# Kernel tuning notes

Measured on AMD Instinct MI355X. Metric: run time of the kernel, lower is better.

## Reference

```python
import math
import jax, jax.numpy as jnp
from jax import lax

D_MODEL = 1024
BATCH = 16
SEQ = 256
DEPTH = 2
DEC_BATCH = 8
DEC_SEQ = 4096
PAST_LEN = 512

GRID_W = 64
N_EVEN = (DEPTH + 1) // 2
N_ODD = DEPTH // 2
CHUNK = 128
Q_BLOCK = 128
EPS = 1e-6
ROPE_BASE = 10000.0
A_HEADS = 4
A_QK = 64
A_V = 2 * A_QK
A_QKW = A_HEADS * 2 * A_QK
A_WIDTH = A_HEADS * A_V
N_FREQ = A_QK // 4
B_GROUPS = 4
B_CH = 128
B_WIDTH = B_GROUPS * B_CH
MIX0 = A_WIDTH + B_WIDTH
IN0 = 2 * A_QKW + A_WIDTH + 2 * B_WIDTH
C_HEADS = 4
C_INNER = D_MODEL
C_HD = C_INNER // C_HEADS
IN1 = 2 * C_INNER + 4 * C_HEADS
D_FF = ((8 * D_MODEL // 3 + 127) // 128) * 128
N_MOD = 6


def _rmsnorm(x, w):
    xf = x.astype(jnp.float32)
    y = xf * lax.rsqrt(jnp.mean(xf * xf, axis=-1, keepdims=True) + EPS)
    return (y * w.astype(jnp.float32)).astype(x.dtype)


def _ada(cond, w, b):
    mod = jax.nn.silu(cond) @ w + b
    return jnp.split(mod[..., None, :], N_MOD, axis=-1)


def _modulate(x, w, shift, scale):
    return _rmsnorm(x, w) * (1 + scale) + shift


def _dwconv3(x, w, b):
    xp = jnp.pad(x, ((0, 0), (1, 1), (0, 0)))
    return xp[:, :-2] * w[0] + xp[:, 1:-1] * w[1] + xp[:, 2:] * w[2] + b


def _axial_rope_tables(length):
    n_rows = length // GRID_W
    rows = jnp.repeat(jnp.arange(n_rows, dtype=jnp.float32), GRID_W)
    cols = jnp.tile(jnp.arange(GRID_W, dtype=jnp.float32), n_rows)
    inv = ROPE_BASE ** (-jnp.arange(N_FREQ, dtype=jnp.float32) / N_FREQ)
    ang = jnp.stack([rows[:, None] * inv, cols[:, None] * inv], axis=1)
    return jnp.cos(ang), jnp.sin(ang)


def _rope(x, cos, sin):
    xs = x.reshape(*x.shape[:-1], 2, 2, N_FREQ)
    x1, x2 = xs[..., 0, :], xs[..., 1, :]
    c = cos.reshape(cos.shape[0], 1, 1, 2, N_FREQ).astype(x.dtype)
    s = sin.reshape(sin.shape[0], 1, 1, 2, N_FREQ).astype(x.dtype)
    out = jnp.stack([x1 * c - x2 * s, x2 * c + x1 * s], axis=-2)
    return out.reshape(x.shape)


def _diff_attention(q, k, v, lam):
    Bn, Lq = q.shape[:2]
    nb = Lq // Q_BLOCK
    qb = jnp.moveaxis(q.reshape(Bn, nb, Q_BLOCK, *q.shape[2:]), 1, 0)
    scale = A_QK ** -0.5

    def block(qi):
        s = jnp.einsum('bqhmd,bkhmd->mbhqk', qi, k).astype(jnp.float32) * scale
        p = jax.nn.softmax(s, axis=-1)
        w = (p[0] - lam * p[1]).astype(v.dtype)
        return jnp.einsum('bhqk,bkhe->bqhe', w, v)

    out = lax.map(block, qb)
    return jnp.moveaxis(out, 0, 1).reshape(Bn, Lq, A_HEADS, A_V)


def _chunk_gmlp(u, v, norm_w, w_s, b_s):
    Bn, L, _ = u.shape
    vc = _rmsnorm(v, norm_w).reshape(Bn, L // CHUNK, CHUNK, B_GROUPS, B_CH)
    s = jnp.einsum('gts,bnsgc->bntgc', w_s, vc) + b_s.T[:, :, None]
    return u * s.reshape(Bn, L, B_WIDTH)


def _even_mixer(h, layer_idx, w_in, lq1, lk1, lq2, lk2, subln_w, gn_w, w_s, b_s, w_out,
                rope=None, ctx_k=None, ctx_v=None):
    Bn, L, _ = h.shape
    z = h @ w_in
    q, k, v, gu, gv = jnp.split(z, [A_QKW, 2 * A_QKW, 2 * A_QKW + A_WIDTH,
                                    2 * A_QKW + A_WIDTH + B_WIDTH], axis=-1)
    q = q.reshape(Bn, L, A_HEADS, 2, A_QK)
    k = k.reshape(Bn, L, A_HEADS, 2, A_QK)
    v = v.reshape(Bn, L, A_HEADS, A_V)
    k_own, v_own = k, v
    if rope is not None:
        q = _rope(q, *rope)
        k = jnp.concatenate([ctx_k.reshape(Bn, -1, A_HEADS, 2, A_QK).astype(k.dtype),
                             _rope(k, *rope)], axis=1)
        v = jnp.concatenate([ctx_v.astype(v.dtype), v], axis=1)
    lam_init = 0.8 - 0.6 * math.exp(-0.3 * layer_idx)
    f32 = jnp.float32
    lam = (jnp.exp(jnp.sum(lq1.astype(f32) * lk1.astype(f32)))
           - jnp.exp(jnp.sum(lq2.astype(f32) * lk2.astype(f32))) + lam_init)
    a = _diff_attention(q, k, v, lam)
    a = (_rmsnorm(a, subln_w) * (1 - lam_init)).reshape(Bn, L, A_WIDTH)
    g = _chunk_gmlp(jax.nn.gelu(gu), jax.nn.gelu(gv), gn_w, w_s, b_s)
    y = jnp.concatenate([a, g], axis=-1) @ w_out
    return y, k_own.reshape(Bn, L, A_HEADS, 2 * A_QK), v_own


def _mlstm_scan(q, k, v, li, lf, C0, n0, m0):
    Bn, H, L, _ = q.shape
    nc = L // CHUNK

    def chunks(t):
        return jnp.moveaxis(t.reshape(Bn, H, nc, CHUNK, *t.shape[3:]), 2, 0)

    lower = jnp.tril(jnp.ones((CHUNK, CHUNK), dtype=bool))

    def step(carry, xs):
        C, n, m = carry
        qc, kc, vc, ic, fc = xs
        b = jnp.cumsum(fc, axis=-1)
        a_inter = b + m[..., None]
        d = jnp.where(lower, b[..., :, None] - b[..., None, :] + ic[..., None, :], -jnp.inf)
        m_t = jnp.maximum(a_inter, jnp.max(d, axis=-1))
        w_inter = jnp.exp(a_inter - m_t)
        s = jnp.einsum('bhtd,bhsd->bhts', qc, kc) * jnp.exp(d - m_t[..., None])
        num = (jnp.einsum('bhts,bhse->bhte', s, vc)
               + w_inter[..., None] * jnp.einsum('bhtd,bhde->bhte', qc, C))
        den = jnp.sum(s, axis=-1) + w_inter * jnp.einsum('bhtd,bhd->bht', qc, n)
        h = num / jnp.maximum(jnp.abs(den), jnp.exp(-m_t))[..., None]
        b_end = b[..., -1]
        g = b_end[..., None] - b + ic
        m_new = jnp.maximum(b_end + m, jnp.max(g, axis=-1))
        decay = jnp.exp(b_end + m - m_new)
        ws = jnp.exp(g - m_new[..., None])
        C_new = decay[..., None, None] * C + jnp.einsum('bhs,bhsd,bhse->bhde', ws, kc, vc)
        n_new = decay[..., None] * n + jnp.einsum('bhs,bhsd->bhd', ws, kc)
        return (C_new, n_new, m_new), h

    (C, n, m), hs = lax.scan(step, (C0, n0, m0),
                             (chunks(q), chunks(k), chunks(v), chunks(li), chunks(lf)))
    return jnp.moveaxis(hs, 0, 2).reshape(Bn, H, L, -1), C, n, m


def _mlstm_bidir(q, k, v, gates, init_f, init_b):
    rev = lambda t: jnp.flip(t, axis=2)
    h_f, C_f, n_f, m_f = _mlstm_scan(q, k, v, gates[0], jax.nn.log_sigmoid(gates[1]), *init_f)
    h_b, C_b, n_b, m_b = _mlstm_scan(rev(q), rev(k), rev(v), rev(gates[2]),
                                     rev(jax.nn.log_sigmoid(gates[3])), *init_b)
    return h_f + rev(h_b), (C_f, n_f, m_f), (C_b, n_b, m_b)


def _odd_mixer(h, init_f, init_b, w_in, b_g, cw, cb, wq, wk, wv, hn_w, skip, w_out):
    Bn, L, _ = h.shape
    f32 = jnp.float32
    z = h @ w_in
    xm, og, g = jnp.split(z, [C_INNER, 2 * C_INNER], axis=-1)
    xc = jax.nn.silu(_dwconv3(xm, cw, cb))
    heads = lambda t: t.reshape(Bn, L, C_HEADS, C_HD)
    q = jnp.einsum('blhd,hde->bhle', heads(xc), wq).astype(f32)
    k = (jnp.einsum('blhd,hde->bhle', heads(xc), wk) * C_HD ** -0.5).astype(f32)
    v = jnp.einsum('blhd,hde->bhle', heads(xm), wv).astype(f32)
    gates = (g + b_g).astype(f32).reshape(Bn, L, 4, C_HEADS).transpose(2, 0, 3, 1)
    hsum, st_f, st_b = _mlstm_bidir(q, k, v, gates, init_f, init_b)
    hsum = hsum.transpose(0, 2, 1, 3).astype(h.dtype)
    hn = _rmsnorm(hsum, hn_w.reshape(C_HEADS, C_HD)).reshape(Bn, L, C_INNER)
    y = jax.nn.sigmoid(og) * (hn + skip * xc)
    return y @ w_out, st_f, st_b


def _conv_ffn(h, w_up, cw, cb, w_down):
    a, g = jnp.split(h @ w_up, 2, axis=-1)
    return (jax.nn.gelu(_dwconv3(a, cw, cb)) * g) @ w_down


def setup_inputs(seed: int = 0) -> dict:
    key = jax.random.key(seed)
    ks = jax.random.split(key, 48)
    nrm = lambda k, shape, scale: scale * jax.random.normal(k, shape, jnp.float32)
    gain = lambda k, shape: 1.0 + 0.05 * jax.random.normal(k, shape, jnp.float32)
    d = D_MODEL
    f_bias = jnp.broadcast_to(jnp.linspace(3.0, 6.0, C_HEADS, dtype=jnp.float32), (N_ODD, C_HEADS))
    b_gates = jnp.concatenate([
        nrm(ks[20], (N_ODD, C_HEADS), 0.1),
        f_bias + nrm(ks[21], (N_ODD, C_HEADS), 0.01),
        nrm(ks[22], (N_ODD, C_HEADS), 0.1),
        f_bias + nrm(ks[23], (N_ODD, C_HEADS), 0.01)], axis=-1)
    return {
        'x_prompt': nrm(ks[0], (BATCH, SEQ, d), 1.0),
        'x_sample': nrm(ks[1], (DEC_BATCH, DEC_SEQ, d), 1.0),
        'cache_k': nrm(ks[2], (DEC_BATCH, N_EVEN, PAST_LEN, A_HEADS, 2 * A_QK), 1.0),
        'cache_v': nrm(ks[3], (DEC_BATCH, N_EVEN, PAST_LEN, A_HEADS, A_V), 1.0),
        'state_C': nrm(ks[4], (DEC_BATCH, N_ODD, 2, C_HEADS, C_HD, C_HD), 0.05),
        'state_n': nrm(ks[5], (DEC_BATCH, N_ODD, 2, C_HEADS, C_HD), 0.05),
        'state_m': nrm(ks[6], (DEC_BATCH, N_ODD, 2, C_HEADS), 0.5),
        'c': nrm(ks[7], (DEC_BATCH, d), 1.0),
        'c_ctx': nrm(ks[8], (d,), 1.0),
        'w_mod': nrm(ks[9], (DEPTH, d, N_MOD * d), 0.5 * d ** -0.5),
        'b_mod': nrm(ks[10], (DEPTH, N_MOD * d), 0.02),
        'norm1_w': gain(ks[11], (DEPTH, d)),
        'norm2_w': gain(ks[12], (DEPTH, d)),
        'w_in0': nrm(ks[13], (N_EVEN, d, IN0), d ** -0.5),
        'lam_q1': nrm(ks[14], (N_EVEN, A_QK), 0.1),
        'lam_k1': nrm(ks[15], (N_EVEN, A_QK), 0.1),
        'lam_q2': nrm(ks[16], (N_EVEN, A_QK), 0.1),
        'lam_k2': nrm(ks[17], (N_EVEN, A_QK), 0.1),
        'subln_w': gain(ks[18], (N_EVEN, A_V)),
        'gate_norm_w': gain(ks[19], (N_EVEN, B_WIDTH)),
        'w_spatial': nrm(ks[24], (N_EVEN, B_GROUPS, CHUNK, CHUNK), CHUNK ** -0.5),
        'b_spatial': 1.0 + nrm(ks[25], (N_EVEN, B_GROUPS, CHUNK), 0.02),
        'w_out0': nrm(ks[26], (N_EVEN, MIX0, d), MIX0 ** -0.5),
        'w_in1': nrm(ks[27], (N_ODD, d, IN1), d ** -0.5),
        'b_gates': b_gates,
        'mconv_w': nrm(ks[28], (N_ODD, 3, C_INNER), 0.5),
        'mconv_b': nrm(ks[29], (N_ODD, C_INNER), 0.02),
        'w_q': nrm(ks[30], (N_ODD, C_HEADS, C_HD, C_HD), C_HD ** -0.5),
        'w_k': nrm(ks[31], (N_ODD, C_HEADS, C_HD, C_HD), C_HD ** -0.5),
        'w_v': nrm(ks[32], (N_ODD, C_HEADS, C_HD, C_HD), C_HD ** -0.5),
        'head_norm_w': gain(ks[33], (N_ODD, C_INNER)),
        'skip_w': gain(ks[34], (N_ODD, C_INNER)),
        'w_out1': nrm(ks[35], (N_ODD, C_INNER, d), C_INNER ** -0.5),
        'w_up': nrm(ks[36], (DEPTH, d, 2 * D_FF), d ** -0.5),
        'fconv_w': nrm(ks[37], (DEPTH, 3, D_FF), 0.5),
        'fconv_b': nrm(ks[38], (DEPTH, D_FF), 0.02),
        'w_down': nrm(ks[39], (DEPTH, D_FF, d), D_FF ** -0.5),
        'final_norm_w': gain(ks[40], (d,)),
    }


def reference(x_prompt, x_sample, cache_k, cache_v, state_C, state_n, state_m, c, c_ctx,
              w_mod, b_mod, norm1_w, norm2_w,
              w_in0, lam_q1, lam_k1, lam_q2, lam_k2, subln_w, gate_norm_w, w_spatial, b_spatial, w_out0,
              w_in1, b_gates, mconv_w, mconv_b, w_q, w_k, w_v, head_norm_w, skip_w, w_out1,
# ... rest of the reference not shown
```

## Files before the change

kernel.hip:

```cpp
#include <hip/hip_runtime.h>
#include <hip/hip_cooperative_groups.h>
#include <cstdio>
#include <cstdint>
namespace cg = cooperative_groups;

#ifndef MK_PER_PHASE
#define MK_PER_PHASE 0
#endif

#define DI __device__ __forceinline__
#define LAS __attribute__((address_space(3)))
typedef unsigned short bf16_t;
typedef short bf16x8 __attribute__((ext_vector_type(8)));
typedef short s16x4 __attribute__((ext_vector_type(4)));
typedef float f32x2 __attribute__((ext_vector_type(2)));
typedef float f32x4 __attribute__((ext_vector_type(4)));
typedef float f32x16 __attribute__((ext_vector_type(16)));
typedef unsigned u32x2 __attribute__((ext_vector_type(2)));
typedef unsigned u32x4 __attribute__((ext_vector_type(4)));
typedef __bf16 bf16x2_t __attribute__((ext_vector_type(2)));

constexpr int D = 1024, T_CTX = 4096, T_SMP = 32768, T_ALL = 36864, SEQ_C = 256, SEQ_S = 4096, PAST = 512, LKS = 4608;
constexpr int DFF = 2816, NIN0 = 2560, NIN1P = 2304, NIN1 = 2064;
constexpr float EPS = 1e-6f;
// ... 17 lines not shown
constexpr size_t WS_END = 512 * MiB;
constexpr size_t WS_H = WS_S0;
constexpr size_t WS_Q = WS_S1, WS_KS = WS_S1 + 36 * MiB;
constexpr size_t WS_VS = WS_S2, WS_GU = WS_S2 + 36 * MiB;
constexpr size_t WS_GV = WS_S3, WS_KC = WS_S3 + 36 * MiB, WS_VC = WS_S3 + 40 * MiB;
constexpr size_t WS_MIX = WS_S4;
constexpr size_t WS_ASCR = WS_S5;
constexpr size_t WS_UBUF = 73 * MiB, WS_EDGE = 271 * MiB;
constexpr size_t WS_WUP = 469 * MiB, WS_WDOWN = 480 * MiB;
constexpr size_t WS_WIN0 = 486 * MiB, WS_WOUT0 = 491 * MiB;
constexpr size_t WS_XC = WS_S0, WS_XM = WS_S1, WS_HF = WS_S1, WS_OG = WS_S2, WS_Q1 = WS_S3, WS_Y1 = WS_S3, WS_K1 = WS_S4, WS_V1 = WS_S5, WS_HB = WS_S6;
constexpr size_t WS_WIN1 = 493 * MiB, WS_WQKV1 = 498 * MiB;
constexpr size_t WS_WUP1 = WS_S4, WS_WDOWN1 = WS_S4 + 11 * MiB;
static_assert(WS_S6 + SLOT == 505 * MiB && WS_WOUT1 + 2 * MiB <= WS_MOD && WS_GATES + (size_t)T_ALL * 64 <= WS_WOUT1 && WS_RSQC + 147456 <= WS_ZERO_BYTES && WS_BIAS + (size_t)(BIAS_UP1 + 9 * 5632) * 4 <= WS_END && WS_MOD + 442368 <= WS_ROPE, "ws map");
static_assert(WS_UBUF + (size_t)T_ALL * DFF * 2 == WS_EDGE && WS_EDGE + (size_t)144 * 6 * DFF * 4 <= WS_WUP && WS_WOUT0 + 2 * MiB <= WS_S6 + SLOT && WS_WIN0 >= WS_S6, "ws map 2");
static_assert(WS_WQKV1 + 3 * MiB / 2 <= WS_S6 + SLOT && WS_WIN1 >= WS_WOUT0 + 2 * MiB && WS_WDOWN1 + 6 * MiB <= WS_S5 && WS_WUP1 >= WS_EDGE + 10 * MiB, "ws map 3");

constexpr size_t OUT_Y = 0, OUT_CK = (size_t)T_ALL * D, OUT_CV = OUT_CK + 2097152, OUT_SC = OUT_CV + 2097152, OUT_SN = OUT_SC + 8388608, OUT_SM = OUT_SN + 32768;

constexpr int LDS_BYTES = 163840;
constexpr int MISC_OFF = 163840 - 256;

struct Params { const float* in[38]; float* out; unsigned char* ws; int ph_lo, ph_hi, never, pad; };
enum { I_XP = 0, I_XS, I_CK, I_CV, I_SC, I_SN, I_SM, I_C, I_CCTX, I_WMOD, I_BMOD, I_N1W, I_N2W, I_WIN0, I_LQ1, I_LK1, I_LQ2, I_LK2, I_SUBLN, I_GNW, I_WSP, I_BSP, I_WOUT0,
       I_WIN1, I_BG, I_MCW, I_MCB, I_WQ, I_WK, I_WV, I_HNW, I_SKIP, I_WOUT1, I_WUP, I_FCW, I_FCB, I_WDOWN, I_FNW };

DI unsigned cvtpk(float lo, float hi) { f32x2 v = {lo, hi}; bf16x2_t b = __builtin_convertvector(v, bf16x2_t); return __builtin_bit_cast(unsigned, b); }
DI float bf2f(unsigned short b) { return __uint_as_float(((unsigned)b) << 16); }
DI float bflo(unsigned w) { return __uint_as_float(w << 16); }
DI float bfhi(unsigned w) { return __uint_as_float(w & 0xffff0000u); }
DI float silu_f(float x) { return x * __builtin_amdgcn_rcpf(1.f + __builtin_amdgcn_exp2f(-1.4426950408889634f * x)); }
DI float sigmoid_f(float x) { return __builtin_amdgcn_rcpf(1.f + __builtin_amdgcn_exp2f(-1.4426950408889634f * x)); }
DI float gelu_f(float x) { const float t = x * x; const float u = x * (-2.302208198482644f - 0.10294324276f * t); return x * __builtin_amdgcn_rcpf(1.f + __builtin_amdgcn_exp2f(u)); }
DI f32x2 gelu_gate2(f32x2 x, f32x2 g) {
    const f32x2 t = x * x, u = x * (t * -0.10294324276f + -2.302208198482644f);
    f32x2 e; e.x = __builtin_amdgcn_exp2f(u.x); e.y = __builtin_amdgcn_exp2f(u.y);
    const f32x2 d = e + 1.f; f32x2 r; r.x = __builtin_amdgcn_rcpf(d.x); r.y = __builtin_amdgcn_rcpf(d.y);
    return (x * g) * r;
}
DI f32x4 gelu4(const f32x4& v) {
    const f32x2 a = {v[0], v[1]}, b = {v[2], v[3]};
    const f32x2 ta = a * a, tb = b * b, ua = a * (ta * -0.10294324276f + -2.302208198482644f), ub = b * (tb * -0.10294324276f + -2.302208198482644f);
    f32x2 ea, eb; ea.x = __builtin_amdgcn_exp2f(ua.x); ea.y = __builtin_amdgcn_exp2f(ua.y); eb.x = __builtin_amdgcn_exp2f(ub.x); eb.y = __builtin_amdgcn_exp2f(ub.y);
    const f32x2 da = ea + 1.f, db = eb + 1.f; f32x2 ra, rb; ra.x = __builtin_amdgcn_rcpf(da.x); ra.y = __builtin_amdgcn_rcpf(da.y); rb.x = __builtin_amdgcn_rcpf(db.x); rb.y = __builtin_amdgcn_rcpf(db.y);
    const f32x2 ya = a * ra, yb = b * rb; return (f32x4){ya.x, ya.y, yb.x, yb.y};
}
DI f32x4 sigmoid4(const f32x4& v) {
    const f32x2 a = {v[0], v[1]}, b = {v[2], v[3]}, ua = a * -1.4426950408889634f, ub = b * -1.4426950408889634f;
    f32x2 ea, eb; ea.x = __builtin_amdgcn_exp2f(ua.x); ea.y = __builtin_amdgcn_exp2f(ua.y); eb.x = __builtin_amdgcn_exp2f(ub.x); eb.y = __builtin_amdgcn_exp2f(ub.y);
    const f32x2 da = ea + 1.f, db = eb + 1.f;
    return (f32x4){__builtin_amdgcn_rcpf(da.x), __builtin_amdgcn_rcpf(da.y), __builtin_amdgcn_rcpf(db.x), __builtin_amdgcn_rcpf(db.y)};
}
DI float logsigmoid_f(float x) { return fminf(x, 0.f) - __logf(1.f + __expf(-fabsf(x))); }
DI float wave_sum(float v) {
#pragma unroll
    for (int o = 1; o < 64; o <<= 1) v += __shfl_xor(v, o);
    return v;
}
DI float max3f(float a, float b, float c) { float r; asm("v_max3_f32 %0, %1, %2, %3" : "=v"(r) : "v"(a), "v"(b), "v"(c)); return r; }
DI float max2f(float a, float b) { float r; asm("v_max_f32_e32 %0, %1, %2" : "=v"(r) : "v"(a), "v"(b)); return r; }
DI float xhalf_max(float v) { auto rr = __builtin_amdgcn_permlane32_swap(__float_as_uint(v), __float_as_uint(v), false, false); return max2f(__uint_as_float(rr[0]), __uint_as_float(rr[1])); }
DI float xhalf_sum(float v) { auto rr = __builtin_amdgcn_permlane32_swap(__float_as_uint(v), __float_as_uint(v), false, false); return __uint_as_float(rr[0]) + __uint_as_float(rr[1]); }
DI int crow(int reg, int h) { return (reg & 3) + 8 * (reg >> 2) + 4 * h; }
#define MFMA32(a, b, c) __builtin_amdgcn_mfma_f32_32x32x16_bf16((a), (b), (c), 0, 0, 0)
typedef short v4i16_t __attribute__((ext_vector_type(4)));
DI s16x4 ldtr(LAS const unsigned char* p) { return __builtin_bit_cast(s16x4, __builtin_amdgcn_ds_read_tr16_b64_v4i16((LAS v4i16_t*)p)); }
DI bf16x8 cat8(s16x4 lo, s16x4 hi) { return __builtin_shufflevector(lo, hi, 0, 1, 2, 3, 4, 5, 6, 7); }
DI bf16x8 pack8(const f32x16& x, int s) {
    u32x4 p; p[0] = cvtpk(x[8 * s], x[8 * s + 1]); p[1] = cvtpk(x[8 * s + 2], x[8 * s + 3]); p[2] = cvtpk(x[8 * s + 4], x[8 * s + 5]); p[3] = cvtpk(x[8 * s + 6], x[8 * s + 7]);
    return __builtin_bit_cast(bf16x8, p);
}
#define LDS_WAIT() asm volatile("s_waitcnt lgkmcnt(0)" ::: "memory")

#define XB_TMO      128
#define XB_XCNT(j)  (256  + 64 * (j))
#define XB_XSUB(j)  (1280 + 64 * (j))
#define XB_XGEN(j)  (2304 + 64 * (j))
#define XB_TOP      3328
#define XB_TOPGEN   3392
#define XCD_BAR_WORDS 3456
#define XB_SPIN_CAP (1u << 22)
DI unsigned xb_ld(unsigned* p)              { return __hip_atomic_load(p, __ATOMIC_RELAXED, __HIP_MEMORY_SCOPE_AGENT); }
DI unsigned xb_add(unsigned* p, unsigned v) { return __hip_atomic_fetch_add(p, v, __ATOMIC_RELAXED, __HIP_MEMORY_SCOPE_AGENT); }
DI int hw_lane() { int l_; asm volatile("v_mbcnt_lo_u32_b32 %0, -1, 0\n\tv_mbcnt_hi_u32_b32 %0, -1, %0" : "=v"(l_)); return l_; }
// ... 204 lines not shown
        const int region = u.pn >> 1;
        const bool smp = (u.pm >= T_CTX / 256);
        const int cbase = (u.pn & 1) * 256 + wc * 64 + fq * 8;
#pragma unroll
        for (int ai = 0; ai < 2; ++ai)
#pragma unroll
            for (int m = 0; m < 4; ++m) {
                const int row = u.pm * 256 + ai * 128 + wr * 64 + m * 16 + fr;
                const int srow = row - T_CTX, sb = srow >> 12, pos = srow & 4095;
                float ss = 0.f;
#pragma unroll
                for (int bj = 0; bj < 2; ++bj) {
                    const int col = cbase + bj * 32;
                    f32x4 v0 = acc[ai][bj][m][0], v1 = acc[ai][bj][m][1];
                    if (region <= 1) {
                        if (smp) {
                            f32x4 p0, p1;
#pragma unroll
                            for (int i = 0; i < 4; ++i) { p0[i] = __shfl_xor(v0[i], 32); p1[i] = __shfl_xor(v1[i], 32); }
                            const int coord = (bj & 1) ? (pos & 63) : (pos >> 6);
                            const float* tc = rope + coord * 16 + (fq & 1) * 8; const float* tsn = tc + 1024;
                            const f32x4 c0 = *(const f32x4*)tc, c1 = *(const f32x4*)(tc + 4), s0 = *(const f32x4*)tsn, s1 = *(const f32x4*)(tsn + 4);
                            const float sg = (fq & 2) ? 1.f : -1.f;
                            v0 = v0 * c0 + (p0 * s0) * sg; v1 = v1 * c1 + (p1 * s1) * sg;
                        }
                        if (region == 0) { v0 = v0 * ATT_C2; v1 = v1 * ATT_C2; st_bf16x8(Q + (size_t)row * 512 + col, v0, v1); }
                        else if (smp) st_bf16x8(KS + ((size_t)sb * LKS + PAST + pos) * 512 + col, v0, v1);
                        else { float* o = ck + (size_t)row * 512 + col; *(f32x4*)o = v0; *(f32x4*)(o + 4) = v1; st_bf16x8(KC + (size_t)row * 512 + col, v0, v1); }
                    } else if (region == 2) {
                        if (smp) st_bf16x8(VS + ((size_t)sb * LKS + PAST + pos) * 512 + col, v0, v1);
                        else { float* o = cv + (size_t)row * 512 + col; *(f32x4*)o = v0; *(f32x4*)(o + 4) = v1; st_bf16x8(VC + (size_t)row * 512 + col, v0, v1); }
                    } else {
#pragma unroll
                        for (int i = 0; i < 1; ++i) { v0 = gelu4(v0); v1 = gelu4(v1); }
                        if (region == 3) st_bf16x8(GU + (size_t)row * 512 + col, v0, v1);
                        else { st_bf16x8(GV + (size_t)row * 512 + col, v0, v1);
#pragma unroll
                            for (int i = 0; i < 4; ++i) ss += v0[i] * v0[i] + v1[i] * v1[i]; }
                    }
                }
                if (region == 4) { ss += __shfl_xor(ss, 16); ss += __shfl_xor(ss, 32); if (fq == 0) atomicAdd(rowsq + row, ss); }
            }
    }
};

DI f32x4 bf16x4_lo(const u32x4& w) { return (f32x4){__uint_as_float(w.x << 16), __uint_as_float(w.x & 0xffff0000u), __uint_as_float(w.y << 16), __uint_as_float(w.y & 0xffff0000u)}; }
DI f32x4 bf16x4_hi(const u32x4& w) { return (f32x4){__uint_as_float(w.z << 16), __uint_as_float(w.z & 0xffff0000u), __uint_as_float(w.w << 16), __uint_as_float(w.w & 0xffff0000u)}; }
template <bool NEXT, bool BF32> struct EpiRes {
    static constexpr bool PERM = true; static constexpr bool AROW4 = false;
    const float* base_c; const float* base_s; const bf16_t* xb; bf16_t* xo; const float* mod; int gate_off;
    bf16_t* Hn; const float* nw; const float* modn; int sc_off; float* rsq;
    DI void operator()(f32x4 (&acc)[2][2][4][2], const Unit& u, int wr, int wc, int fr, int fq) const {
        asm volatile("" : "+v"(fr), "+v"(fq));
        const int row0 = u.pm * 256 + wr * 64 + fr, col0 = u.pn * 256 + wc * 64 + 8 * fq;
        const bool smp = (u.pm >= T_CTX / 256);
        const int cond = smp ? ((u.pm * 256 - T_CTX) >> 12) : 8;
        const float* g = mod + cond * 6144 + gate_off + col0;
        f32x4 gv[2][2], nv[2][2];
#pragma unroll
        for (int bj = 0; bj < 2; ++bj)
#pragma unroll
            for (int n = 0; n < 2; ++n) { gv[bj][n] = *(const f32x4*)(g + bj * 32 + n * 4);
                if (NEXT) nv[bj][n] = *(const f32x4*)(nw + col0 + bj * 32 + n * 4) * (*(const f32x4*)(modn + cond * 6144 + sc_off + col0 + bj * 32 + n * 4) + 1.f); }
#pragma unroll
        for (int ai = 0; ai < 2; ++ai)
#pragma unroll
            for (int m = 0; m < 4; ++m) {
// ... 98 lines not shown
            if (side ? (k != 0) : (k != 15)) ffn_fix_row(U, edge, cw, pm, side, ch * 8); }
    }
    asm volatile("s_waitcnt vmcnt(0)" ::: "memory");
    __syncthreads();
}

struct EpiIn1 {
    static constexpr bool PERM = true; static constexpr bool AROW4 = false;
    bf16_t *XM, *OG; float* gates; const float* bg; const float* rsq; const float* bias;
    DI void operator()(f32x4 (&acc)[2][2][4][2], const Unit& u, int wr, int wc, int fr, int fq) const {
        asm volatile("" : "+v"(fr), "+v"(fq));
        const int region = u.pn >> 2;
        { const int cond = (u.pm >= T_CTX / 256) ? ((u.pm * 256 - T_CTX) >> 12) : 8;
          const float* bp = bias + cond * NIN1P + u.pn * 256 + wc * 64 + fq * 8;
          const f32x4 b00 = *(const f32x4*)bp, b01 = *(const f32x4*)(bp + 4), b10 = *(const f32x4*)(bp + 32), b11 = *(const f32x4*)(bp + 36);
#pragma unroll
          for (int ai = 0; ai < 2; ++ai)
#pragma unroll
              for (int m = 0; m < 4; ++m) { const float rstd = rsqrtf(rsq[u.pm * 256 + ai * 128 + wr * 64 + m * 16 + fr] * (1.f / D) + EPS);
                  acc[ai][0][m][0] = acc[ai][0][m][0] * rstd + b00; acc[ai][0][m][1] = acc[ai][0][m][1] * rstd + b01;
                  acc[ai][1][m][0] = acc[ai][1][m][0] * rstd + b10; acc[ai][1][m][1] = acc[ai][1][m][1] * rstd + b11; } }
#pragma unroll
        for (int ai = 0; ai < 2; ++ai)
#pragma unroll
            for (int m = 0; m < 4; ++m) {
                const size_t row = (size_t)(u.pm * 256 + ai * 128 + wr * 64 + m * 16 + fr);
#pragma unroll
                for (int bj = 0; bj < 2; ++bj) {
                    const int col = (u.pn & 3) * 256 + wc * 64 + bj * 32 + fq * 8;
                    f32x4 v0 = acc[ai][bj][m][0], v1 = acc[ai][bj][m][1];
                    if (region == 0) st_bf16x8(XM + row * D + col, v0, v1);
                    else if (region == 1) {
#pragma unroll
                        for (int i = 0; i < 1; ++i) { v0 = sigmoid4(v0); v1 = sigmoid4(v1); }
                        st_bf16x8(OG + row * D + col, v0, v1);
                    } else if (bj == 0 && wc == 0 && fq < 2) {
                        const f32x4 b0 = *(const f32x4*)(bg + 8 * fq), b1 = *(const f32x4*)(bg + 8 * fq + 4);
                        v0 = v0 + b0; v1 = v1 + b1;
                        if (fq == 0) {
#pragma unroll
                            for (int i = 0; i < 4; ++i) v1[i] = logsigmoid_f(v1[i]);
                        } else {
#pragma unroll
                            for (int i = 0; i < 4; ++i) v1[i] = logsigmoid_f(v1[i]);
                        }
                        float* o = gates + row * 16 + 8 * fq; *(f32x4*)o = v0; *(f32x4*)(o + 4) = v1;
                    }
                }
            }
    }
};

struct QkvOrder {
    const bf16_t *XC, *XM, *W; int nwg, G, c;
    DI void init(const bf16_t* xc, const bf16_t* xm, const bf16_t* w, int G_, int c_) { XC = xc; XM = xm; W = w; nwg = (T_ALL / 256) * 12; G = G_; c = c_; }
    DI bool next(int i, Unit& u) const {
        const long L = (long)i * G + c; if (L >= nwg) return false;
        const int wgid = (int)(L % 8) * (nwg / 8) + (int)(L / 8);
        u.pm = wgid / 12; u.aux = wgid % 12; u.pn = 0; return true;
    }
    DI const char* a_ptr(const Unit& u) const { const int head = u.aux / 3, j = u.aux % 3; return (const char*)((j == 2 ? XM : XC) + (size_t)u.pm * 256 * D + head * 256); }
    DI const char* b_ptr(const Unit& u) const { return (const char*)(W + (size_t)u.aux * 65536); }
};
struct EpiQkv1 {
    static constexpr bool PERM = true; static constexpr bool AROW4 = false;
    bf16_t *Q1, *K1, *V1;
    DI void operator()(f32x4 (&acc)[2][2][4][2], const Unit& u, int wr, int wc, int fr, int fq) const {
// ... 276 lines not shown
}

constexpr int AK_STR = 144, AV_STR = 320, AK_BYTES = 64 * AK_STR, AV_BYTES = 64 * AV_STR, AKB = 0, AVB = 2 * AK_BYTES, AWSF = AVB + 2 * AV_BYTES, AQ_OFF = AWSF + 2048, AQ_WAVE = 32 * AK_STR;
constexpr float ATT_THR = 8.f;
DI void attn_unit(const Frame& F, const Params& P, const bf16_t* Qb  , const bf16_t* Kb, const bf16_t* Vb, int Lk, bf16_t* Ob  , int hd) {
    int l_tid0 = F.tid; asm volatile("" : "+v"(l_tid0));
    const int tid = l_tid0, lane = tid & 63, wid = F.wave, r = lane & 31, h = lane >> 5, g16 = (lane >> 4) & 1, q4 = (lane & 15) >> 2, p4 = lane & 3;
    LAS unsigned char* lds = F.lds;
    LAS float* wsf = (LAS float*)(lds + AWSF) + wid * 64;
    float* scr = (float*)(P.ws + WS_ASCR) + (size_t)F.vcu * 32768 + wid * 4096;
    const int NT = Lk / 64;
    f32x16 o[4];
#pragma unroll 1
    for (int mp = 0; mp < 2; ++mp) {
        int l_tid1 = tid; asm volatile("" : "+v"(l_tid1));
        const int tid = l_tid1, lane = tid & 63, r = lane & 31, h = lane >> 5, g16 = (lane >> 4) & 1, q4 = (lane & 15) >> 2, p4 = lane & 3;
        const bf16_t* Qw = Qb + (size_t)(wid * 32 + r) * 512 + mp * 64 + 8 * h;
        LAS unsigned char* qlds = lds + AQ_OFF + wid * AQ_WAVE + r * AK_STR + h * 16;
        bf16x8 qreg[4];
#pragma unroll
        for (int ks = 0; ks < 4; ++ks) qreg[ks] = *(const bf16x8*)(Qw + 16 * ks);
        const bf16_t* Kg = Kb + mp * 64;
        const unsigned kvo = (unsigned)((tid >> 3) * 512 + (tid & 7) * 8), vvo = (unsigned)((tid >> 4) * 512 + (tid & 15) * 8);
        const int kdst = (tid >> 3) * AK_STR + (tid & 7) * 16, vdst0 = (tid >> 4) * AV_STR + (tid & 15) * 16, vdst1 = vdst0 + 32 * AV_STR;
        u32x4 k2r = {};
        { const u32x4 k0 = *(const u32x4*)(Kg + kvo), v0 = *(const u32x4*)(Vb + vvo), v1 = *(const u32x4*)(Vb + 32 * 512 + vvo);
          *(LAS u32x4*)(lds + AKB + kdst) = k0; *(LAS u32x4*)(lds + AVB + vdst0) = v0; *(LAS u32x4*)(lds + AVB + vdst1) = v1;
          if (NT > 1) { const u32x4 k1 = *(const u32x4*)(Kg + (size_t)64 * 512 + kvo); *(LAS u32x4*)(lds + AKB + AK_BYTES + kdst) = k1; }
          if (NT > 2) k2r = *(const u32x4*)(Kg + (size_t)128 * 512 + kvo); }
        __syncthreads();
#pragma unroll
        for (int e = 0; e < 4; ++e) o[e] = f32x16{};
        float mhat = 0.f, lsum = 0.f;
        const f32x16 z16 = f32x16{};
        bf16x8 pa00, pa01, pa10, pa11;
        f32x16 p0, p1;
        bf16x8 kf[8];
#define ATT_KLD(KBUF) do { _Pragma("unroll") for (int ks = 0; ks < 4; ++ks) { \
                kf[ks] = *(const LAS bf16x8*)(lds + (KBUF) + r * AK_STR + ks * 32 + h * 16); \
                kf[4 + ks] = *(const LAS bf16x8*)(lds + (KBUF) + (32 + r) * AK_STR + ks * 32 + h * 16); } } while (0)
#define ATT_QKM() do { __builtin_amdgcn_sched_barrier(0); \
            p0 = MFMA32(kf[0], qreg[0], z16); p1 = MFMA32(kf[4], qreg[0], z16); \
            _Pragma("unroll") for (int ks = 1; ks < 4; ++ks) { p0 = MFMA32(kf[ks], qreg[ks], p0); p1 = MFMA32(kf[4 + ks], qreg[ks], p1); } \
            asm volatile("s_nop 15\n\ts_nop 7" : "+v"(p0), "+v"(p1));      \
        } while (0)
#define ATT_MAX(RM) do { float ra_ = max3f(p0[0], p0[1], p1[0]), rb_ = max3f(p0[2], p0[3], p1[1]); ra_ = max3f(ra_, p1[2], p1[3]); \
            _Pragma("unroll") for (int i = 4; i < 16; i += 4) { ra_ = max3f(ra_, p0[i], p0[i + 1]); rb_ = max3f(rb_, p0[i + 2], p0[i + 3]); ra_ = max3f(ra_, p1[i], p1[i + 1]); rb_ = max3f(rb_, p1[i + 2], p1[i + 3]); } \
            RM = max2f(ra_, rb_); RM = xhalf_max(RM); } while (0)
#define ATT_EXP() do { float sacc = 0.f; \
            f32x2 sa2_ = {0.f, 0.f}, sb2_ = {0.f, 0.f}; const f32x2 nm2_ = {-mhat, -mhat}; \
            _Pragma("unroll") for (int i = 0; i < 16; i += 2) { const f32x2 a2_ = (f32x2){p0[i], p0[i + 1]} + nm2_, b2_ = (f32x2){p1[i], p1[i + 1]} + nm2_; \
                p0[i] = __builtin_amdgcn_exp2f(a2_.x); p0[i + 1] = __builtin_amdgcn_exp2f(a2_.y); p1[i] = __builtin_amdgcn_exp2f(b2_.x); p1[i + 1] = __builtin_amdgcn_exp2f(b2_.y); \
                sa2_ += (f32x2){p0[i], p0[i + 1]}; sb2_ += (f32x2){p1[i], p1[i + 1]}; } \
            sa2_ += sb2_; sacc = sa2_.x + sa2_.y; \
            lsum += sacc; } while (0)
#define ATT_VLD(DST, VBUF, E) do { LAS const unsigned char* ve_ = lds + (VBUF) + (4 * h + q4) * AV_STR + (16 * g16 + 4 * p4) * 2 + (E) * 64; \
            DST[0] = cat8(ldtr(ve_), ldtr(ve_ + 8 * AV_STR)); DST[1] = cat8(ldtr(ve_ + 16 * AV_STR), ldtr(ve_ + 24 * AV_STR)); \
            DST[2] = cat8(ldtr(ve_ + 32 * AV_STR), ldtr(ve_ + 40 * AV_STR)); DST[3] = cat8(ldtr(ve_ + 48 * AV_STR), ldtr(ve_ + 56 * AV_STR)); } while (0)
#define ATT_PV(SRC, E) do { o[E] = MFMA32(pa00, SRC[0], o[E]); o[E] = MFMA32(pa01, SRC[1], o[E]); o[E] = MFMA32(pa10, SRC[2], o[E]); o[E] = MFMA32(pa11, SRC[3], o[E]); } while (0)
        ATT_KLD(AKB); ATT_QKM();
        { float rm; ATT_MAX(rm); mhat = rm;
          ATT_EXP(); pa00 = pack8(p0, 0); pa01 = pack8(p0, 1); pa10 = pack8(p1, 0); pa11 = pack8(p1, 1); }
        if (NT > 1) ATT_KLD(AKB + AK_BYTES);
        __syncthreads();
        if (NT > 2) *(LAS u32x4*)(lds + AKB + kdst) = k2r;
        __syncthreads();
#pragma unroll 1
        for (int t = 0; t < NT; ++t) {
            const int vcur = AVB + (t & 1) * AV_BYTES, vnxt = AVB + AV_BYTES - (t & 1) * AV_BYTES, knxt = AKB + AK_BYTES - (t & 1) * AK_BYTES, kfar = AKB + (t & 1) * AK_BYTES;
            const bool m1 = (t + 1 < NT), m2 = (t + 2 < NT), m3 = (t + 3 < NT);
            u32x4 kr = {}, v0 = {}, v1 = {};
            if (m3) kr = *(const u32x4*)(Kg + (size_t)(t + 3) * 64 * 512 + kvo);
            if (m1) { const size_t go = (size_t)(t + 1) * 64 * 512; v0 = *(const u32x4*)(Vb + go + vvo); v1 = *(const u32x4*)(Vb + go + 32 * 512 + vvo); }
            bf16x8 va_[4], vb_[4]; bool resc = false;
            ATT_VLD(va_, vcur, 0);
            if (m1) {
                ATT_QKM();
                float rm; ATT_MAX(rm); rm -= mhat;
                if (__any(rm > ATT_THR)) {
                    const float dl = fmaxf(rm, 0.f); mhat += dl;
                    const float f = __builtin_amdgcn_exp2f(-dl); lsum *= f; if (h == 0) wsf[r] = f; resc = true; }
                ATT_VLD(vb_, vcur, 1);
                __builtin_amdgcn_s_setprio(1);
                ATT_PV(va_, 0); ATT_VLD(va_, vcur, 2); ATT_PV(vb_, 1); ATT_VLD(vb_, vcur, 3); ATT_PV(va_, 2); ATT_PV(vb_, 3);
                ATT_EXP();
                bf16x8 n00 = pack8(p0, 0), n01 = pack8(p0, 1), n10 = pack8(p1, 0), n11 = pack8(p1, 1);
                asm volatile("" : "+v"(n00), "+v"(n01), "+v"(n10), "+v"(n11)); __builtin_amdgcn_s_setprio(0);
#pragma unroll
                for (int i = 0; i < 16; ++i) { __builtin_amdgcn_sched_group_barrier(0x008, 1, 0); __builtin_amdgcn_sched_group_barrier(0x002, 6, 0); }
                if (resc) {
#pragma unroll
                    for (int reg = 0; reg < 16; ++reg) { const float fr_ = wsf[crow(reg, h)];
#pragma unroll
                        for (int e = 0; e < 4; ++e) o[e][reg] *= fr_; } }
                pa00 = n00; pa01 = n01; pa10 = n10; pa11 = n11;
            } else {
                ATT_VLD(vb_, vcur, 1); ATT_PV(va_, 0); ATT_VLD(va_, vcur, 2); ATT_PV(vb_, 1); ATT_VLD(vb_, vcur, 3); ATT_PV(va_, 2); ATT_PV(vb_, 3);
            }
            if (m2) ATT_KLD(kfar);
            if (m3) *(LAS u32x4*)(lds + knxt + kdst) = kr;
            if (m1) { *(LAS u32x4*)(lds + vnxt + vdst0) = v0; *(LAS u32x4*)(lds + vnxt + vdst1) = v1; }
            __syncthreads();
        }
#undef ATT_KLD
#undef ATT_QKM
#undef ATT_MAX
#undef ATT_EXP
#undef ATT_VLD
#undef ATT_PV
        lsum = xhalf_sum(lsum);
        { int l_lane = lane; asm volatile("" : "+v"(l_lane));
        const int lane = l_lane, r = lane & 31, h = lane >> 5;
        if (h == 0) wsf[32 + r] = 1.f / lsum;
        if (mp == 0) {
#pragma unroll
            for (int reg = 0; reg < 16; ++reg) { const float li = wsf[32 + crow(reg, h)];
#pragma unroll
                for (int e = 0; e < 4; ++e) scr[(e * 16 + reg) * 64 + lane] = o[e][reg] * li; }
        } else {
            const float* sw = P.in[I_SUBLN];
            const float lam = *(const float*)(P.ws + WS_LAM);
            float swv[4];
#pragma unroll
            for (int e = 0; e < 4; ++e) swv[e] = sw[32 * e + r];
#pragma unroll
            for (int reg = 0; reg < 16; ++reg) { const float li = wsf[32 + crow(reg, h)];
                float v[4], ss = 0.f;
#pragma unroll
                for (int e = 0; e < 4; ++e) { v[e] = scr[(e * 16 + reg) * 64 + lane] - lam * (o[e][reg] * li); ss += v[e] * v[e]; }
#pragma unroll
// ... 33 lines not shown
    v += dpp_id<0x111, 0xf>(0.f, v); v += dpp_id<0x112, 0xf>(0.f, v); v += dpp_id<0x114, 0xf>(0.f, v); v += dpp_id<0x118, 0xf>(0.f, v);
    v += dpp_id<0x142, 0xa>(0.f, v);
    v += dpp_id<0x143, 0xc>(0.f, v);
    return v;
}
DI float scan_max(float v, int lane) {
    const float ninf = -__builtin_inff();
    v = fmaxf(v, dpp_id<0x111, 0xf>(ninf, v)); v = fmaxf(v, dpp_id<0x112, 0xf>(ninf, v)); v = fmaxf(v, dpp_id<0x114, 0xf>(ninf, v)); v = fmaxf(v, dpp_id<0x118, 0xf>(ninf, v));
    v = fmaxf(v, dpp_id<0x142, 0xa>(ninf, v));
    v = fmaxf(v, dpp_id<0x143, 0xc>(ninf, v));
    return v;
}
template <int TB> DI void mlstm_main(LAS unsigned char* lds, bf16x8 (&qf)[16], const bf16_t* qrow_hi  , int eh, int wid, int lane, bf16_t* hp  , int hstride  ) {
    const int r = lane & 31, h = lane >> 5, g16 = (lane >> 4) & 1, q4 = (lane & 15) >> 2, p4 = lane & 3;
    LAS float* UV = (LAS float*)(lds + ML_UV); LAS float* MV = (LAS float*)(lds + ML_MV); LAS float* WI = (LAS float*)(lds + ML_WI); LAS float* CL = (LAS float*)(lds + ML_CL);
    LAS float* DEN = (LAS float*)(lds + ML_DEN) + wid * 32; LAS float* QN = (LAS float*)(lds + ML_QN) + wid * 32;
    const bf16x8 zero8 = {0, 0, 0, 0, 0, 0, 0, 0};
#pragma unroll
    for (int ks = 8; ks < 16; ++ks) qf[ks] = *(const bf16x8*)(qrow_hi + 16 * (ks - 8));
    f32x16 sT[TB + 1], ni = f32x16{}, qn = f32x16{};
#pragma unroll
    for (int st = 0; st <= TB; ++st) sT[st] = f32x16{};
    LAS const unsigned char* kb = lds + ML_KT + r * MK_STR + h * 16;
    LAS const unsigned char* cb = lds + ML_CT + (32 * eh + r) * MK_STR + h * 16;
    LAS const unsigned char* nb = lds + ((r == 0) ? ML_NB : ML_ZR) + h * 16;
    const float Mt = MV[32 * TB + r]; float rs = 0.f;
#define ML_SMMA(ST) do { _Pragma("unroll") for (int ks = 0; ks < 16; ++ks) { const bf16x8 kf = *(const LAS bf16x8*)(kb + (ST) * 32 * MK_STR + ks * 32); sT[ST] = MFMA32(kf, qf[ks], sT[ST]); } } while (0)
#define ML_PBLK(ST) do { _Pragma("unroll") for (int g = 0; g < 4; ++g) { \
            const f32x4 u4 = *(const LAS f32x4*)(UV + 32 * (ST) + 8 * g + 4 * h); \
            _Pragma("unroll") for (int i = 0; i < 4; ++i) { \
                float v = sT[ST][4 * g + i] * __builtin_amdgcn_exp2f(fminf(u4[i] - Mt, 0.f)); \
                if ((ST) == TB) v = (8 * g + 4 * h + i <= r) ? v : 0.f; \
                sT[ST][4 * g + i] = v; rs += v; } } } while (0)
    ML_SMMA(0);
    __builtin_amdgcn_sched_barrier(0);
#pragma unroll
    for (int st = 1; st <= TB; ++st) {
        ML_SMMA(st); ML_PBLK(st - 1);
#pragma unroll
        for (int i = 0; i < 16; ++i) { __builtin_amdgcn_sched_group_barrier(0x008, 1, 0); __builtin_amdgcn_sched_group_barrier(0x002, 7, 0); }
        __builtin_amdgcn_sched_barrier(0);
    }
#pragma unroll
    for (int ks = 0; ks < 16; ++ks) {
        const bf16x8 cf = *(const LAS bf16x8*)(cb + ks * 32);
        ni = MFMA32(qf[ks], cf, ni);
        const bf16x8 nf = *(const LAS bf16x8*)(nb + ks * 32);
        qn = MFMA32(qf[ks], nf, qn);
    }
    ML_PBLK(TB);
#pragma unroll
    for (int i = 0; i < 32; ++i) { __builtin_amdgcn_sched_group_barrier(0x008, 1, 0); __builtin_amdgcn_sched_group_barrier(0x002, 4, 0); }
#undef ML_SMMA
#undef ML_PBLK
    __builtin_amdgcn_sched_barrier(0);
    rs = xhalf_sum(rs);
    if (h == 0) DEN[r] = rs;
    if (r == 0) {
#pragma unroll
        for (int g = 0; g < 4; ++g) { f32x4 t4 = {qn[4 * g], qn[4 * g + 1], qn[4 * g + 2], qn[4 * g + 3]}; *(LAS f32x4*)(QN + 8 * g + 4 * h) = t4; } }
    f32x16 nA = f32x16{};
    LAS const unsigned char* vb = lds + ML_VT + (4 * h + q4) * MV_STR + (32 * eh + 16 * g16 + 4 * p4) * 2;
#pragma unroll
    for (int st = 0; st <= TB; ++st) {
#pragma unroll
        for (int s2 = 0; s2 < 2; ++s2) { LAS const unsigned char* vp = vb + (32 * st + 16 * s2) * MV_STR;
            nA = MFMA32(pack8(sT[st], s2), cat8(ldtr(vp), ldtr(vp + 8 * MV_STR)), nA); } }
    __builtin_amdgcn_sched_barrier(0);
    bf16_t* hl = hp + (long)hstride * (4 * h) + r;
#pragma unroll
    for (int g = 0; g < 4; ++g) {
        const f32x4 wi4 = *(const LAS f32x4*)(WI + 32 * TB + 8 * g + 4 * h), cl4 = *(const LAS f32x4*)(CL + 32 * TB + 8 * g + 4 * h);
        const f32x4 de4 = *(const LAS f32x4*)(DEN + 8 * g + 4 * h), qn4 = *(const LAS f32x4*)(QN + 8 * g + 4 * h);
#pragma unroll
        for (int i = 0; i < 4; ++i) {
            const float den = de4[i] + wi4[i] * qn4[i];
            const float hv = (nA[4 * g + i] + wi4[i] * ni[4 * g + i]) * __builtin_amdgcn_rcpf(fmaxf(fabsf(den), cl4[i]));
            hl[(long)hstride * (8 * g + i)] = (bf16_t)(cvtpk(hv, 0.f) & 0xffffu); }
        __builtin_amdgcn_sched_barrier(0); }
}
DI void mlstm_item(const Frame& F, const Params& P, int R0, int L, int sidx  , bool ctx, int hd, int dir, int sl) {
    unsigned char* ws = P.ws;
    const int wid = F.wave, tb = (wid < 4) ? wid : 7 - wid, eh = wid >> 2;
    LAS unsigned char* lds = F.lds;
    LAS float* UV = (LAS float*)(lds + ML_UV); LAS float* MV = (LAS float*)(lds + ML_MV); LAS float* WI = (LAS float*)(lds + ML_WI); LAS float* CL = (LAS float*)(lds + ML_CL);
    LAS bf16_t* WSB = (LAS bf16_t*)(lds + ML_WSB); LAS bf16_t* NB = (LAS bf16_t*)(lds + ML_NB);
    LAS float* DEN = (LAS float*)(lds + ML_DEN) + wid * 32; LAS float* QN = (LAS float*)(lds + ML_QN) + wid * 32; LAS float* NF = (LAS float*)(lds + ML_NF);
    const bf16_t* Q1 = (const bf16_t*)(ws + WS_Q1); const bf16_t* K1 = (const bf16_t*)(ws + WS_K1); const bf16_t* V1 = (const bf16_t*)(ws + WS_V1);
    const float* GATES = (const float*)(ws + WS_GATES);
    bf16_t* HO = (bf16_t*)(ws + (dir ? WS_HB : WS_HF));
    const int nc = L / 128;
    f32x16 Cacc[2]; float m_prev = 0.f;
    {
        int l_tid0 = F.tid; asm volatile("" : "+v"(l_tid0));
        const int tid = l_tid0, lane = tid & 63, r = lane & 31, h = lane >> 5;
#pragma unroll
        for (int dt = 0; dt < 2; ++dt) Cacc[dt] = f32x16{};
        if (!ctx) {
            const size_t sbase = ((size_t)(sidx * 2 + dir) * 4 + hd);
            const float* C0 = P.in[I_SC] + sbase * 65536;
// ... 336 lines not shown
```

Before: 3.343 ms.

## Fold max subtraction into MFMA accumulator, scalarize activations, reorder V loads, raise mLSTM priority

```diff
diff --git a/kernel.hip b/kernel.hip
--- a/kernel.hip
+++ b/kernel.hip
@@ -73,24 +73,12 @@
 DI float silu_f(float x) { return x * __builtin_amdgcn_rcpf(1.f + __builtin_amdgcn_exp2f(-1.4426950408889634f * x)); }
 DI float sigmoid_f(float x) { return __builtin_amdgcn_rcpf(1.f + __builtin_amdgcn_exp2f(-1.4426950408889634f * x)); }
 DI float gelu_f(float x) { const float t = x * x; const float u = x * (-2.302208198482644f - 0.10294324276f * t); return x * __builtin_amdgcn_rcpf(1.f + __builtin_amdgcn_exp2f(u)); }
+typedef float f32x2 __attribute__((ext_vector_type(2)));
 DI f32x2 gelu_gate2(f32x2 x, f32x2 g) {
     const f32x2 t = x * x, u = x * (t * -0.10294324276f + -2.302208198482644f);
     f32x2 e; e.x = __builtin_amdgcn_exp2f(u.x); e.y = __builtin_amdgcn_exp2f(u.y);
     const f32x2 d = e + 1.f; f32x2 r; r.x = __builtin_amdgcn_rcpf(d.x); r.y = __builtin_amdgcn_rcpf(d.y);
     return (x * g) * r;
-}
-DI f32x4 gelu4(const f32x4& v) {
-    const f32x2 a = {v[0], v[1]}, b = {v[2], v[3]};
-    const f32x2 ta = a * a, tb = b * b, ua = a * (ta * -0.10294324276f + -2.302208198482644f), ub = b * (tb * -0.10294324276f + -2.302208198482644f);
-    f32x2 ea, eb; ea.x = __builtin_amdgcn_exp2f(ua.x); ea.y = __builtin_amdgcn_exp2f(ua.y); eb.x = __builtin_amdgcn_exp2f(ub.x); eb.y = __builtin_amdgcn_exp2f(ub.y);
-    const f32x2 da = ea + 1.f, db = eb + 1.f; f32x2 ra, rb; ra.x = __builtin_amdgcn_rcpf(da.x); ra.y = __builtin_amdgcn_rcpf(da.y); rb.x = __builtin_amdgcn_rcpf(db.x); rb.y = __builtin_amdgcn_rcpf(db.y);
-    const f32x2 ya = a * ra, yb = b * rb; return (f32x4){ya.x, ya.y, yb.x, yb.y};
-}
-DI f32x4 sigmoid4(const f32x4& v) {
-    const f32x2 a = {v[0], v[1]}, b = {v[2], v[3]}, ua = a * -1.4426950408889634f, ub = b * -1.4426950408889634f;
-    f32x2 ea, eb; ea.x = __builtin_amdgcn_exp2f(ua.x); ea.y = __builtin_amdgcn_exp2f(ua.y); eb.x = __builtin_amdgcn_exp2f(ub.x); eb.y = __builtin_amdgcn_exp2f(ub.y);
-    const f32x2 da = ea + 1.f, db = eb + 1.f;
-    return (f32x4){__builtin_amdgcn_rcpf(da.x), __builtin_amdgcn_rcpf(da.y), __builtin_amdgcn_rcpf(db.x), __builtin_amdgcn_rcpf(db.y)};
 }
 DI float logsigmoid_f(float x) { return fminf(x, 0.f) - __logf(1.f + __expf(-fabsf(x))); }
 DI float wave_sum(float v) {
@@ -361,7 +349,7 @@
                         else { float* o = cv + (size_t)row * 512 + col; *(f32x4*)o = v0; *(f32x4*)(o + 4) = v1; st_bf16x8(VC + (size_t)row * 512 + col, v0, v1); }
                     } else {
 #pragma unroll
-                        for (int i = 0; i < 1; ++i) { v0 = gelu4(v0); v1 = gelu4(v1); }
+                        for (int i = 0; i < 4; ++i) { v0[i] = gelu_f(v0[i]); v1[i] = gelu_f(v1[i]); }
                         if (region == 3) st_bf16x8(GU + (size_t)row * 512 + col, v0, v1);
                         else { st_bf16x8(GV + (size_t)row * 512 + col, v0, v1);
 #pragma unroll
@@ -526,7 +514,7 @@
                     if (region == 0) st_bf16x8(XM + row * D + col, v0, v1);
                     else if (region == 1) {
 #pragma unroll
-                        for (int i = 0; i < 1; ++i) { v0 = sigmoid4(v0); v1 = sigmoid4(v1); }
+                        for (int i = 0; i < 4; ++i) { v0[i] = sigmoid_f(v0[i]); v1[i] = sigmoid_f(v1[i]); }
                         st_bf16x8(OG + row * D + col, v0, v1);
                     } else if (bj == 0 && wc == 0 && fq < 2) {
                         const f32x4 b0 = *(const f32x4*)(bg + 8 * fq), b1 = *(const f32x4*)(bg + 8 * fq + 4);
@@ -869,7 +857,7 @@
 #pragma unroll
         for (int e = 0; e < 4; ++e) o[e] = f32x16{};
         float mhat = 0.f, lsum = 0.f;
-        const f32x16 z16 = f32x16{};
+        f32x16 negm = f32x16{};
         bf16x8 pa00, pa01, pa10, pa11;
         f32x16 p0, p1;
         bf16x8 kf[8];
@@ -877,7 +865,7 @@
                 kf[ks] = *(const LAS bf16x8*)(lds + (KBUF) + r * AK_STR + ks * 32 + h * 16); \
                 kf[4 + ks] = *(const LAS bf16x8*)(lds + (KBUF) + (32 + r) * AK_STR + ks * 32 + h * 16); } } while (0)
 #define ATT_QKM() do { __builtin_amdgcn_sched_barrier(0); \
-            p0 = MFMA32(kf[0], qreg[0], z16); p1 = MFMA32(kf[4], qreg[0], z16); \
+            p0 = MFMA32(kf[0], qreg[0], negm); p1 = MFMA32(kf[4], qreg[0], negm); \
             _Pragma("unroll") for (int ks = 1; ks < 4; ++ks) { p0 = MFMA32(kf[ks], qreg[ks], p0); p1 = MFMA32(kf[4 + ks], qreg[ks], p1); } \
             asm volatile("s_nop 15\n\ts_nop 7" : "+v"(p0), "+v"(p1));      \
         } while (0)
@@ -885,11 +873,7 @@
             _Pragma("unroll") for (int i = 4; i < 16; i += 4) { ra_ = max3f(ra_, p0[i], p0[i + 1]); rb_ = max3f(rb_, p0[i + 2], p0[i + 3]); ra_ = max3f(ra_, p1[i], p1[i + 1]); rb_ = max3f(rb_, p1[i + 2], p1[i + 3]); } \
             RM = max2f(ra_, rb_); RM = xhalf_max(RM); } while (0)
 #define ATT_EXP() do { float sacc = 0.f; \
-            f32x2 sa2_ = {0.f, 0.f}, sb2_ = {0.f, 0.f}; const f32x2 nm2_ = {-mhat, -mhat}; \
-            _Pragma("unroll") for (int i = 0; i < 16; i += 2) { const f32x2 a2_ = (f32x2){p0[i], p0[i + 1]} + nm2_, b2_ = (f32x2){p1[i], p1[i + 1]} + nm2_; \
-                p0[i] = __builtin_amdgcn_exp2f(a2_.x); p0[i + 1] = __builtin_amdgcn_exp2f(a2_.y); p1[i] = __builtin_amdgcn_exp2f(b2_.x); p1[i + 1] = __builtin_amdgcn_exp2f(b2_.y); \
-                sa2_ += (f32x2){p0[i], p0[i + 1]}; sb2_ += (f32x2){p1[i], p1[i + 1]}; } \
-            sa2_ += sb2_; sacc = sa2_.x + sa2_.y; \
+            _Pragma("unroll") for (int i = 0; i < 16; ++i) { p0[i] = __builtin_amdgcn_exp2f(p0[i]); p1[i] = __builtin_amdgcn_exp2f(p1[i]); sacc += p0[i] + p1[i]; } \
             lsum += sacc; } while (0)
 #define ATT_VLD(DST, VBUF, E) do { LAS const unsigned char* ve_ = lds + (VBUF) + (4 * h + q4) * AV_STR + (16 * g16 + 4 * p4) * 2 + (E) * 64; \
             DST[0] = cat8(ldtr(ve_), ldtr(ve_ + 8 * AV_STR)); DST[1] = cat8(ldtr(ve_ + 16 * AV_STR), ldtr(ve_ + 24 * AV_STR)); \
@@ -897,6 +881,8 @@
 #define ATT_PV(SRC, E) do { o[E] = MFMA32(pa00, SRC[0], o[E]); o[E] = MFMA32(pa01, SRC[1], o[E]); o[E] = MFMA32(pa10, SRC[2], o[E]); o[E] = MFMA32(pa11, SRC[3], o[E]); } while (0)
         ATT_KLD(AKB); ATT_QKM();
         { float rm; ATT_MAX(rm); mhat = rm;
+#pragma unroll
+          for (int i = 0; i < 16; ++i) { p0[i] -= rm; p1[i] -= rm; negm[i] = -mhat; }
           ATT_EXP(); pa00 = pack8(p0, 0); pa01 = pack8(p0, 1); pa10 = pack8(p1, 0); pa11 = pack8(p1, 1); }
         if (NT > 1) ATT_KLD(AKB + AK_BYTES);
         __syncthreads();
@@ -910,14 +896,15 @@
             if (m3) kr = *(const u32x4*)(Kg + (size_t)(t + 3) * 64 * 512 + kvo);
             if (m1) { const size_t go = (size_t)(t + 1) * 64 * 512; v0 = *(const u32x4*)(Vb + go + vvo); v1 = *(const u32x4*)(Vb + go + 32 * 512 + vvo); }
             bf16x8 va_[4], vb_[4]; bool resc = false;
-            ATT_VLD(va_, vcur, 0);
             if (m1) {
                 ATT_QKM();
-                float rm; ATT_MAX(rm); rm -= mhat;
+                float rm; ATT_MAX(rm);
                 if (__any(rm > ATT_THR)) {
                     const float dl = fmaxf(rm, 0.f); mhat += dl;
+#pragma unroll
+                    for (int i = 0; i < 16; ++i) { p0[i] -= dl; p1[i] -= dl; negm[i] = -mhat; }
                     const float f = __builtin_amdgcn_exp2f(-dl); lsum *= f; if (h == 0) wsf[r] = f; resc = true; }
-                ATT_VLD(vb_, vcur, 1);
+                ATT_VLD(va_, vcur, 0); ATT_VLD(vb_, vcur, 1);
                 __builtin_amdgcn_s_setprio(1);
                 ATT_PV(va_, 0); ATT_VLD(va_, vcur, 2); ATT_PV(vb_, 1); ATT_VLD(vb_, vcur, 3); ATT_PV(va_, 2); ATT_PV(vb_, 3);
                 ATT_EXP();
@@ -932,7 +919,7 @@
                         for (int e = 0; e < 4; ++e) o[e][reg] *= fr_; } }
                 pa00 = n00; pa01 = n01; pa10 = n10; pa11 = n11;
             } else {
-                ATT_VLD(vb_, vcur, 1); ATT_PV(va_, 0); ATT_VLD(va_, vcur, 2); ATT_PV(vb_, 1); ATT_VLD(vb_, vcur, 3); ATT_PV(va_, 2); ATT_PV(vb_, 3);
+                ATT_VLD(va_, vcur, 0); ATT_VLD(vb_, vcur, 1); ATT_PV(va_, 0); ATT_VLD(va_, vcur, 2); ATT_PV(vb_, 1); ATT_VLD(vb_, vcur, 3); ATT_PV(va_, 2); ATT_PV(vb_, 3);
             }
             if (m2) ATT_KLD(kfar);
             if (m3) *(LAS u32x4*)(lds + knxt + kdst) = kr;
@@ -1032,6 +1019,7 @@
                 float v = sT[ST][4 * g + i] * __builtin_amdgcn_exp2f(fminf(u4[i] - Mt, 0.f)); \
                 if ((ST) == TB) v = (8 * g + 4 * h + i <= r) ? v : 0.f; \
                 sT[ST][4 * g + i] = v; rs += v; } } } while (0)
+    __builtin_amdgcn_s_setprio(1);
     ML_SMMA(0);
     __builtin_amdgcn_sched_barrier(0);
 #pragma unroll
@@ -1066,6 +1054,7 @@
 #pragma unroll
         for (int s2 = 0; s2 < 2; ++s2) { LAS const unsigned char* vp = vb + (32 * st + 16 * s2) * MV_STR;
             nA = MFMA32(pack8(sT[st], s2), cat8(ldtr(vp), ldtr(vp + 8 * MV_STR)), nA); } }
+    __builtin_amdgcn_s_setprio(0);
     __builtin_amdgcn_sched_barrier(0);
     bf16_t* hl = hp + (long)hstride * (4 * h) + r;
 #pragma unroll
```

New measurement: 3.322 ms, median of 2. Within noise of the previous version (-0.6%).
